# Kernel tuning notes

Hardware: AMD Instinct MI355X
Metric: run time of the kernel (lower is better)

## Reference

```python
"""Hybrid parallel-head-group backbone for a flow-matching generator over latent tokens.

Two trunk layers; each layer = adaLN-modulated RMSNorm -> ONE combined input projection whose
columns are split among three parallel head groups (multi-head latent attention with a
decoupled 2-D axial rotary key, FNet-style 2-D Fourier mixing, short gated depthwise conv),
per-group RMSNorm, concatenation, ONE output projection, gated residual; then an adaLN-modulated
gated ConvFFN (depthwise width-3 conv on the gate branch). Context tokens form an un-noised
prefix processed by the same weights, modulated by c_ctx, reading only context tokens.

Inputs : x (BATCH, SEQ, D_MODEL), c (BATCH, D_MODEL), ctx (BATCH, CTX_LEN, D_MODEL), c_ctx (D_MODEL,)
         plus per-layer parameters stacked on a leading DEPTH axis.
Output : latent stream (BATCH, SEQ, D_MODEL).
"""
import jax, jax.numpy as jnp
from jax import lax

D_MODEL = 1024
BATCH = 8
SEQ = 2048
DEPTH = 2

CTX_LEN = 256
GRID_W = 64
MLA_HEADS = 4
QK_NOPE = 128
QK_ROPE = 64
V_DIM = 128
Q_LORA = 384
KV_LORA = 256
MLA_W = MLA_HEADS * V_DIM
FNET_GROUPS = 4
FNET_W = 256
CONV_W = 256
D_MIX = MLA_W + FNET_W + CONV_W
MLA_IN = Q_LORA + KV_LORA + QK_ROPE
D_IN = MLA_IN + FNET_W + 3 * CONV_W
D_FF = 2816
ROPE_THETA = 10000.0
Q_BLOCK = 128
EPS = 1e-6
SM_SCALE = (QK_NOPE + QK_ROPE) ** -0.5


def rmsnorm(x, g):
    xf = x.astype(jnp.float32)
    y = xf * lax.rsqrt(jnp.mean(xf * xf, axis=-1, keepdims=True) + EPS)
    return (y * g.astype(jnp.float32)).astype(x.dtype)


def modulate(h, shift, scale):
    return h * (1 + scale) + shift


def dwconv3(x, w, b):
    xp = jnp.pad(x, ((0, 0), (1, 1), (0, 0)))
    return xp[:, :-2] * w[0] + xp[:, 1:-1] * w[1] + xp[:, 2:] * w[2] + b


def axial_rope_tables(n_tokens):
    rows = n_tokens // GRID_W
    r = jnp.repeat(jnp.arange(rows), GRID_W).astype(jnp.float32)
    cidx = jnp.tile(jnp.arange(GRID_W), rows).astype(jnp.float32)
    half = QK_ROPE // 2
    inv = ROPE_THETA ** (-jnp.arange(0, half, 2, dtype=jnp.float32) / half)
    ang = jnp.stack([r[:, None] * inv, cidx[:, None] * inv], axis=1)
    return jnp.cos(ang), jnp.sin(ang)


def apply_axial_rope(x, cos, sin):
    shp = x.shape
    xf = x.astype(jnp.float32).reshape(shp[:-1] + (2, 2, QK_ROPE // 4))
    x1, x2 = xf[..., 0, :], xf[..., 1, :]
    out = jnp.stack([x1 * cos - x2 * sin, x1 * sin + x2 * cos], axis=-2)
    return out.reshape(shp).astype(x.dtype)


def mla_project(p, w_uq, q_norm_g, w_ukv, kv_norm_g, rope):
    cq = rmsnorm(p[..., :Q_LORA], q_norm_g)
    ckv = rmsnorm(p[..., Q_LORA:Q_LORA + KV_LORA], kv_norm_g)
    k_rope = p[..., Q_LORA + KV_LORA:]
    q = jnp.einsum('blr,rhd->blhd', cq, w_uq)
    kv = jnp.einsum('blr,rhd->blhd', ckv, w_ukv)
    q_nope, q_rope = q[..., :QK_NOPE], q[..., QK_NOPE:]
    k_nope, v = kv[..., :QK_NOPE], kv[..., QK_NOPE:]
    if rope is not None:
        cos, sin = rope
        q_rope = apply_axial_rope(q_rope, cos[:, None], sin[:, None])
        k_rope = apply_axial_rope(k_rope, cos, sin)
    return q_nope, q_rope, k_nope, k_rope, v


def mla_attend(q_n, q_r, k_n, k_r, v):
    s = (jnp.einsum('bqhd,bkhd->bhqk', q_n, k_n)
         + jnp.einsum('bqhr,bkr->bhqk', q_r, k_r)).astype(jnp.float32) * SM_SCALE
    p = jax.nn.softmax(s, axis=-1).astype(v.dtype)
    return jnp.einsum('bhqk,bkhd->bqhd', p, v)


def mla_attend_blocked(q_n, q_r, k_n, k_r, v):
    B, L, H, _ = q_n.shape
    nb = L // Q_BLOCK
    qn_b = jnp.moveaxis(q_n.reshape(B, nb, Q_BLOCK, H, QK_NOPE), 1, 0)
    qr_b = jnp.moveaxis(q_r.reshape(B, nb, Q_BLOCK, H, QK_ROPE), 1, 0)
    out = lax.map(lambda qs: mla_attend(qs[0], qs[1], k_n, k_r, v), (qn_b, qr_b))
    return jnp.moveaxis(out, 0, 1).reshape(B, L, H * V_DIM)


def fourier_mix(u):
    B, L, _ = u.shape
    ug = u.astype(jnp.float32).reshape(B, L, FNET_GROUPS, FNET_W // FNET_GROUPS)
    y = jnp.fft.fft2(ug, axes=(1, 3), norm='ortho').real
    return y.reshape(B, L, FNET_W).astype(u.dtype)


def short_gated_conv(p, w, b):
    bg, cg, xv = p[..., :CONV_W], p[..., CONV_W:2 * CONV_W], p[..., 2 * CONV_W:]
    return bg * dwconv3(cg * xv, w, b)


def merge_groups(att, p_rest, sconv_w, sconv_b, out_norm_g, w_out):
    y_f = fourier_mix(p_rest[..., :FNET_W])
    y_c = short_gated_conv(p_rest[..., FNET_W:], sconv_w, sconv_b)
    y = jnp.concatenate([rmsnorm(att, out_norm_g[:MLA_W]),
                         rmsnorm(y_f, out_norm_g[MLA_W:MLA_W + FNET_W]),
                         rmsnorm(y_c, out_norm_g[MLA_W + FNET_W:])], axis=-1)
    return y @ w_out


def conv_ffn(x, shift, scale, g, w_up, cw, cb, w_down):
    h = modulate(rmsnorm(x, g), shift, scale)
    u = h @ w_up
    gate = dwconv3(u[..., :D_FF], cw, cb)
    return (jax.nn.silu(gate) * u[..., D_FF:]) @ w_down


def setup_inputs(seed: int = 0) -> dict:
    key = jax.random.key(seed)
    ks = jax.random.split(key, 24)
    f32 = jnp.float32
    nrm = lambda k, shp, s: jax.random.normal(k, shp, f32) * s
    L = DEPTH
    return {
        "x": nrm(ks[0], (BATCH, SEQ, D_MODEL), 1.0),
        "c": nrm(ks[1], (BATCH, D_MODEL), 1.0),
        "ctx": nrm(ks[2], (BATCH, CTX_LEN, D_MODEL), 1.0),
        "c_ctx": nrm(ks[3], (D_MODEL,), 1.0),
        "ada_w": nrm(ks[4], (L, D_MODEL, 6 * D_MODEL), D_MODEL ** -0.5),
        "ada_b": nrm(ks[5], (L, 6 * D_MODEL), 0.02),
        "norm1_g": 1.0 + nrm(ks[6], (L, D_MODEL), 0.02),
        "w_in": nrm(ks[7], (L, D_MODEL, D_IN), D_MODEL ** -0.5),
        "q_norm_g": 1.0 + nrm(ks[8], (L, Q_LORA), 0.02),
        "kv_norm_g": 1.0 + nrm(ks[9], (L, KV_LORA), 0.02),
        "w_uq": nrm(ks[10], (L, Q_LORA, MLA_HEADS, QK_NOPE + QK_ROPE), Q_LORA ** -0.5),
        "w_ukv": nrm(ks[11], (L, KV_LORA, MLA_HEADS, QK_NOPE + V_DIM), KV_LORA ** -0.5),
        "sconv_w": nrm(ks[12], (L, 3, CONV_W), 3 ** -0.5),
        "sconv_b": nrm(ks[13], (L, CONV_W), 0.02),
        "out_norm_g": 1.0 + nrm(ks[14], (L, D_MIX), 0.02),
        "w_out": nrm(ks[15], (L, D_MIX, D_MODEL), D_MIX ** -0.5),
        "norm2_g": 1.0 + nrm(ks[16], (L, D_MODEL), 0.02),
        "w_up": nrm(ks[17], (L, D_MODEL, 2 * D_FF), D_MODEL ** -0.5),
        "ffconv_w": nrm(ks[18], (L, 3, D_FF), 3 ** -0.5),
        "ffconv_b": nrm(ks[19], (L, D_FF), 0.02),
        "w_down": nrm(ks[20], (L, D_FF, D_MODEL), D_FF ** -0.5),
        "final_g": 1.0 + nrm(ks[21], (D_MODEL,), 0.02),
    }


def reference(x, c, ctx, c_ctx, ada_w, ada_b, norm1_g, w_in, q_norm_g, kv_norm_g, w_uq, w_ukv,
              sconv_w, sconv_b, out_norm_g, w_out, norm2_g, w_up, ffconv_w, ffconv_b, w_down,
              final_g):
    B, S, _ = x.shape
    rope = axial_rope_tables(S)
    x_lat, x_ctx = x, ctx
    for l in range(DEPTH):
        last = l == DEPTH - 1
        mod_l = (jax.nn.silu(c) @ ada_w[l] + ada_b[l])[:, None, :]
        mod_c = (jax.nn.silu(c_ctx) @ ada_w[l] + ada_b[l])[None, None, :]
        sh1, sc1, ga1, sh2, sc2, ga2 = jnp.split(mod_l, 6, axis=-1)
        csh1, csc1, cga1, csh2, csc2, cga2 = jnp.split(mod_c, 6, axis=-1)

        p_lat = modulate(rmsnorm(x_lat, norm1_g[l]), sh1, sc1) @ w_in[l]
        p_ctx = modulate(rmsnorm(x_ctx, norm1_g[l]), csh1, csc1) @ w_in[l]
        ql_n, ql_r, kl_n, kl_r, vl = mla_project(p_lat[..., :MLA_IN], w_uq[l], q_norm_g[l],
                                                 w_ukv[l], kv_norm_g[l], rope)
        qc_n, qc_r, kc_n, kc_r, vc = mla_project(p_ctx[..., :MLA_IN], w_uq[l], q_norm_g[l],
                                                 w_ukv[l], kv_norm_g[l], None)
        k_n = jnp.concatenate([kc_n, kl_n], axis=1)
        k_r = jnp.concatenate([kc_r, kl_r], axis=1)
        v = jnp.concatenate([vc, vl], axis=1)
        att_lat = mla_attend_blocked(ql_n, ql_r, k_n, k_r, v)
        y_lat = merge_groups(att_lat, p_lat[..., MLA_IN:], sconv_w[l], sconv_b[l],
                             out_norm_g[l], w_out[l])
        x_lat_new = x_lat + ga1 * y_lat
        if not last:
            att_ctx = mla_attend(qc_n, qc_r, kc_n, kc_r, vc).reshape(B, -1, MLA_W)
            y_ctx = merge_groups(att_ctx, p_ctx[..., MLA_IN:], sconv_w[l], sconv_b[l],
                                 out_norm_g[l], w_out[l])
            x_ctx = x_ctx + cga1 * y_ctx
        x_lat = x_lat_new

        x_lat = x_lat + ga2 * conv_ffn(x_lat, sh2, sc2, norm2_g[l], w_up[l], ffconv_w[l],
                                       ffconv_b[l], w_down[l])
        if not last:
            x_ctx = x_ctx + cga2 * conv_ffn(x_ctx, csh2, csc2, norm2_g[l], w_up[l], ffconv_w[l],
                                            ffconv_b[l], w_down[l])
    return rmsnorm(x_lat, final_g)
```

## Files before the change

### kernel.hip

```cpp
#include <hip/hip_runtime.h>
#include <hip/hip_bf16.h>
#include <cstdio>
#include <cstdint>
#include <cmath>
namespace pg8 {
#define PG8_LAS __attribute__((address_space(3)))
typedef unsigned short bf16_t;
typedef short bf16x8 __attribute__((ext_vector_type(8)));
typedef float f32x4 __attribute__((ext_vector_type(4)));
typedef float f32x2 __attribute__((ext_vector_type(2)));
typedef unsigned u32x4 __attribute__((ext_vector_type(4)));
typedef unsigned u32x2 __attribute__((ext_vector_type(2)));
constexpr int BM = 256, BK = 64, HALF = 128, HTB = HALF * BK * 2  , STAGE_BYTES = 8 * HTB, NXCD = 8, WGM = 8;

__host__ __device__ __forceinline__ int lds_byte(int r, int c) { const int st = (r >> 4) * 2 + (c >> 5), rr = r & 15, cc = c & 31, ob = rr * 64 + cc * 2; return st * 1024 + (ob ^ (((ob >> 9) & 1) << 5)); }
__host__ __device__ __forceinline__ void stage_rc(int b, int& R, int& C) { const int st = b / 1024, sb = b % 1024, swz = sb ^ (((sb >> 9) & 1) << 5); R = (st >> 1) * 16 + swz / 64; C = (st & 1) * 32 + (swz % 64) / 2; }
__host__ __device__ __forceinline__ int perm32(int rho) { const int n = rho >> 4, i = rho & 15; return 8 * (i >> 2) + 4 * n + (i & 3); }

struct Unit { int pm, pn, arow, kofs, kofb, nt, aux; };
struct Gemm { const bf16_t* A; const bf16_t* Bt; int nM, nN, ldb, lda; };

struct StaticOrder {
    int nM, nN, nwg, G, c, ntk;
    __device__ __forceinline__ void init(int nM_, int nN_, int G_, int c_, int K_) { nM = nM_; nN = nN_; nwg = nM * nN; G = G_; c = c_; ntk = K_ / BK; }
// ... 408 lines not shown
                    u32x4 w; w.x = cvt_pk_bf16(v0[0], v0[1]); w.y = cvt_pk_bf16(v0[2], v0[3]); w.z = cvt_pk_bf16(v1[0], v1[1]); w.w = cvt_pk_bf16(v1[2], v1[3]);
                    gst<u32x4>(act, ((unsigned)g * 2816u + (unsigned)gc) * 2u, w); } }
            asm volatile("" ::: "memory");
        }
        asm volatile("s_waitcnt lgkmcnt(0)" ::: "memory"); __builtin_amdgcn_s_barrier(); asm volatile("" ::: "memory");
    }
};
}
namespace att {
using bf16x8 = __attribute__((ext_vector_type(8))) short;
using s16x4  = __attribute__((ext_vector_type(4))) short;
using f32x16 = __attribute__((ext_vector_type(16))) float;
using u32x4  = __attribute__((ext_vector_type(4))) unsigned;
typedef unsigned short bf16_t;
constexpr int NW = 8, QBLK = 32, KVBLK = 64;
constexpr int LDQ = 768, LDK = 768, LDV = 512, LDO = 1024;
constexpr float SCALE = 0.07216878364870322f;
constexpr float THR = 8.f;
constexpr int SHM_V = KVBLK * 128 * 2, SHM_K = KVBLK * 192 * 2;
constexpr int OFF_V = 0, OFF_K = 2 * SHM_V, OFF_WS = 2 * SHM_V + 2 * SHM_K, OFF_QR = OFF_WS + NW * 64 * 4, SHM_ATTN = OFF_QR + NW * 4096;
#define KSWZ(row, colB) ((row) * 384 + ((colB) ^ (((row) & 7) << 4)))
#define SBAR() __builtin_amdgcn_sched_barrier(0)
__device__ __forceinline__ int crow(int r, int hi) { return (r & 3) + 8 * (r >> 2) + 4 * hi; }
__device__ __forceinline__ unsigned cvtpk(float lo, float hi) { unsigned r; asm volatile("v_cvt_pk_bf16_f32 %0, %1, %2" : "=v"(r) : "v"(lo), "v"(hi)); return r; }

__device__ __forceinline__ void partialSM(f32x16& p0, f32x16& p1, float& m_reg, float& mn, float& alpha) {
  constexpr float C = SCALE * 1.4426950408889634f;
  float pmax = p0[0];
#pragma unroll
  for (int r = 1; r < 16; ++r) pmax = fmaxf(pmax, p0[r]);
#pragma unroll
// ... 162 lines not shown
constexpr size_t WS_DFT = 52 * MiB;
constexpr size_t WS_DFTC = 68 * MiB;
constexpr size_t WS_CST = 68 * MiB + 256 * 1024;
constexpr size_t WS_WF = 248 * MiB;
constexpr size_t WS_XCTX = 69 * MiB;
constexpr size_t WS_XN = 77 * MiB;
constexpr size_t WS_Q = WS_XN, WS_YC = WS_XN + 27 * MiB;
constexpr size_t WS_P = 113 * MiB;
constexpr size_t WS_YCAT = WS_P, WS_ACT = WS_P;
constexpr size_t WS_YFP = WS_P + 36 * MiB;
constexpr size_t WS_K = 185 * MiB;
constexpr size_t WS_V = 212 * MiB;
constexpr size_t WS_CPART = 212 * MiB;
constexpr size_t WS_ZT = 230 * MiB;
constexpr size_t WS_ZTC = WS_ZT + 16 * MiB;
constexpr size_t WS_SSX = 250 * MiB;
constexpr size_t WS_PB = 252 * MiB;
constexpr size_t WS_UB = 253 * MiB;
constexpr size_t WS_END = 254 * MiB;
static_assert(WS_WQKV + 2 * WQKV_STRIDE <= WS_WOUT && WS_WOUT + 2 * WOUT_STRIDE <= WS_WUP && WS_WUP + 2 * WUP_STRIDE <= WS_WDOWN && WS_WDOWN + 2 * WDOWN_STRIDE <= WS_DFT, "weights map");
static_assert(WS_SSQ + (size_t)MT * 80 <= WS_WIN && WS_XN + (size_t)MT * DM * 2 <= WS_P && WS_P + (size_t)MT * NIN * 2 <= WS_K && WS_K + (size_t)MT * 768 * 2 <= WS_V && WS_V + (size_t)MT * 512 * 2 <= WS_ZT, "activation map");
static_assert(WS_ACT + (size_t)MT * FF * 2 <= WS_V && WS_YC + (size_t)MT * 256 * 2 <= WS_P, "overlay map");
constexpr int CW_BAR = 4096;

constexpr int RING_OFF = 0, RING_BYTES = 131072;
constexpr int LDSCTL_OFF = RING_BYTES, MISC_OFF = LDSCTL_OFF + 320, PTR_OFF = LDSCTL_OFF + 512, EPIX_OFF = LDSCTL_OFF + 1024;
constexpr int LDS_BYTES = 163840;
static_assert(EPIX_OFF + 6400 * 4 <= LDS_BYTES, "LDS map");

#define GAS __attribute__((address_space(1)))
// ... 133 lines not shown
            for (int e = 0; e < 4; ++e) { float v = acc[r][e]; v += __shfl_xor(v, 16); v += __shfl_xor(v, 32); if (kr == 0) RED[(F.wave * 9 + r) * 64 + 4 * cl + e] = v; }
        __syncthreads();
        for (int i = F.tid; i < 576; i += 512) { const int r = i >> 6, col = i & 63; float s = 0.f;
#pragma unroll
            for (int w = 0; w < 8; ++w) s += RED[(w * 9 + r) * 64 + col];
            MOD[(size_t)(l * 9 + r) * 6144 + 64 * cb + col] = s + inptr(F, I_ADAB)[l * 6144 + 64 * cb + col]; }
        __syncthreads();
    }
    if (F.bx == 255 % F.G && defer == 0) {
        float* RC = (float*)(ws + WS_ROPE); float* RS = RC + 1024;
        for (int idx = F.tid; idx < 1024; idx += 512) { const int pos = idx >> 4, i = idx & 15; const float inv = powf(10000.0f, -(float)(2 * i) / 32.0f); const float ang = (float)pos * inv; RC[idx] = cosf(ang); RS[idx] = sinf(ang); }
    }
    LAS float* scr = (LAS float*)(F.lds + F.wave * 16384);
    constexpr int I_WINA = 22 * 16, I_WINB = 24 * 16, I_PAD = 8, I_FOLD = 64, I_UQ = 6 * 24, I_UKV = 4 * 32, I_OUT = 16 * 32, I_UP = 16 * 176, I_DOWN = 44 * 32;
    constexpr int PER_LAYER = I_WINA + I_WINB + I_PAD + I_FOLD + I_UQ + I_UKV + I_OUT + I_UP + I_DOWN;
    constexpr int I_DFT = 2048, I_DFTC = 256, I_CST = 512;
    constexpr int NITEMS = 2 * PER_LAYER + I_DFT + I_DFTC + I_CST;
    for (int it = gw; it < NITEMS; it += NGW) {
        int r = it;
        { int cat = 2; if (r < 2 * PER_LAYER) { const int q = r % PER_LAYER;
              cat = q < I_WINA + I_WINB + I_PAD ? 1 : q < I_WINA + I_WINB + I_PAD + I_FOLD ? 3 : q < I_WINA + I_WINB + I_PAD + I_FOLD + I_UQ + I_UKV + I_OUT ? 4 : q < PER_LAYER - I_DOWN ? 5 : 6; }
          if (!((sub >> cat) & 1)) continue;
          const int dcls = (r < 2 * PER_LAYER && cat >= 4) ? (r < PER_LAYER ? 1 : 2) : 0; if (dcls != defer) continue; }
        if (r < 2 * PER_LAYER) {
            const int l = r / PER_LAYER; r -= l * PER_LAYER;
            bf16* WinT = (bf16*)(ws + WS_WIN + l * WIN_STRIDE);
            const float* win = inptr(F, I_WIN) + (size_t)l * 1024 * 1728;
            if (r < I_WINA) { const int kb = r / 22, nb = r % 22; tr_item(win, 1728, 64 * kb, 32 * nb, WinT, 1024, 32 * nb, nullptr, scr, F.lane); continue; } r -= I_WINA;
            if (r < I_WINB) { const int kb = r / 24, nb = r % 24; tr_item(win, 1728, 64 * kb, 960 + 32 * nb, WinT, 1024, 1280 + 32 * nb, nullptr, scr, F.lane); continue; } r -= I_WINB;
            if (r < I_PAD) { const v4u z = {0u, 0u, 0u, 0u};
#pragma unroll
                for (int j = 0; j < 16; ++j) { const int q = j * 64 + F.lane; *(GAS v4u*)(WinT + (size_t)(704 + 8 * r + (q >> 7)) * 1024 + (q & 127) * 8) = z; } continue; } r -= I_PAD;
            if (r < I_FOLD) { bf16* WF = (bf16*)(ws + WS_WF) + (size_t)l * 1024 * 256;
#pragma unroll 4
                for (int i = 0; i < 16; ++i) { const int k = 16 * r + i; const f32x4 v = *(const GAS f32x4*)(win + (size_t)k * 1728 + 704 + 4 * F.lane);
                    v2u o; o.x = pk2(v[0], v[1]); o.y = pk2(v[2], v[3]); *(GAS v2u*)(WF + (size_t)k * 256 + 4 * F.lane) = o; } continue; } r -= I_FOLD;
            if (r < I_UQ) { const int kb = r / 24, nb = r % 24; tr_item(inptr(F, I_WUQ) + (size_t)l * 384 * 768, 768, 64 * kb, 32 * nb, (bf16*)(ws + WS_WQKV + l * WQKV_STRIDE), 384, 32 * nb, inptr(F, I_QNG) + l * 384, scr, F.lane, (nb % 6) >= 4); continue; } r -= I_UQ;
            if (r < I_UKV) { const int kb = r / 32, nb = r % 32; tr_item(inptr(F, I_WUKV) + (size_t)l * 256 * 1024, 1024, 64 * kb, 32 * nb, (bf16*)(ws + WS_WQKV + l * WQKV_STRIDE) + (size_t)768 * 384, 384, 32 * nb, inptr(F, I_KVNG) + l * 256, scr, F.lane); continue; } r -= I_UKV;
            if (r < I_OUT) { const int kb = r / 32, nb = r % 32; tr_item(inptr(F, I_WOUT) + (size_t)l * 1024 * 1024, 1024, 64 * kb, 32 * nb, (bf16*)(ws + WS_WOUT + l * WOUT_STRIDE), 1024, 32 * nb, inptr(F, I_ONG) + l * 1024, scr, F.lane); continue; } r -= I_OUT;
            if (r < I_UP) { const int kb = r / 176, nb = r % 176;
                const int j = nb >> 3, h = (nb >> 2) & 1, q = nb & 3;
                tr_item(inptr(F, I_WUP) + (size_t)l * 1024 * NUP, NUP, 64 * kb, h * FF + 128 * j + 32 * q, (bf16*)(ws + WS_WUP + l * WUP_STRIDE), 1024, 32 * nb, nullptr, scr, F.lane); continue; } r -= I_UP;
            { const int kb = r / 32, nb = r % 32; tr_item(inptr(F, I_WDOWN) + (size_t)l * FF * 1024, 1024, 64 * kb, 32 * nb, (bf16*)(ws + WS_WDOWN + l * WDOWN_STRIDE), FF, 32 * nb, nullptr, scr, F.lane); continue; }
        }
        r -= 2 * PER_LAYER;
        if (r < I_DFT) { const int k1 = r; bf16* D = (bf16*)(ws + WS_DFT) + (size_t)k1 * 4096;
#pragma unroll
            for (int j = 0; j < 8; ++j) { const int n0 = 512 * j + 8 * F.lane; float v[8];
#pragma unroll
                for (int e = 0; e < 8; ++e) { const int n = n0 + e, n1 = n & 2047; const float x = (float)((k1 * n1) & 2047) * (1.0f / 1024.0f); v[e] = (n < 2048) ? cospif(x) : -sinpif(x); }
                v4u o; o.x = pk2(v[0], v[1]); o.y = pk2(v[2], v[3]); o.z = pk2(v[4], v[5]); o.w = pk2(v[6], v[7]); *(GAS v4u*)(D + n0) = o; }
            continue; }
        r -= I_DFT;
        if (r >= I_DFTC) { r -= I_DFTC;
            const int sn = r >> 8, g = (r >> 6) & 3, k2 = r & 63; float v[4];
#pragma unroll
            for (int e = 0; e < 4; ++e) { const int j = 4 * F.lane + e; const float x = (float)((k2 * (j & 63)) & 63) * (1.0f / 32.0f); v[e] = ((j >> 6) == g) ? (sn ? sinpif(x) : cospif(x)) : 0.0f; }
            v2u o; o.x = pk2(v[0], v[1]); o.y = pk2(v[2], v[3]); *(GAS v2u*)((bf16*)(ws + WS_CST) + (size_t)r * 256 + 4 * F.lane) = o; continue; }
        { const int k1 = r; bf16* D = (bf16*)(ws + WS_DFTC) + (size_t)k1 * 512; const int n0 = 8 * F.lane; float v[8];
#pragma unroll
            for (int e = 0; e < 8; ++e) { const int n = n0 + e, n1 = n & 255; const float x = (float)((k1 * n1) & 255) * (1.0f / 128.0f); v[e] = (n < 256) ? cospif(x) : -sinpif(x); }
            v4u o; o.x = pk2(v[0], v[1]); o.y = pk2(v[2], v[3]); o.z = pk2(v[4], v[5]); o.w = pk2(v[6], v[7]); *(GAS v4u*)(D + n0) = o; }
    }
}

__device__ __forceinline__ void bias_item(const bf16* WT, int n, const float* mod  , int shofs, float* out, int N, int lane) {
// ... 67 lines not shown
            if (t > 0) { cg0 = *(const GAS v2u*)(pr - NIN + 1536 + c); xv0 = *(const GAS v2u*)(pr - NIN + 1792 + c); }
            if (t < L - 1) { cg2 = *(const GAS v2u*)(pr + NIN + 1536 + c); xv2 = *(const GAS v2u*)(pr + NIN + 1792 + c); }
            const f32x4 w0 = *(const f32x4*)(scw + c), w1 = *(const f32x4*)(scw + 256 + c), w2 = *(const f32x4*)(scw + 512 + c), bb = *(const f32x4*)(scb + c);
            float y[4];
#pragma unroll
            for (int e = 0; e < 4; ++e) { const unsigned sh = (e & 1) * 16; const unsigned m = 0xffffu;
                const unsigned b_ = ((e < 2 ? bgv.x : bgv.y) >> sh) & m;
                const unsigned c0_ = ((e < 2 ? cg0.x : cg0.y) >> sh) & m, x0_ = ((e < 2 ? xv0.x : xv0.y) >> sh) & m;
                const unsigned c1_ = ((e < 2 ? cg1.x : cg1.y) >> sh) & m, x1_ = ((e < 2 ? xv1.x : xv1.y) >> sh) & m;
                const unsigned c2_ = ((e < 2 ? cg2.x : cg2.y) >> sh) & m, x2_ = ((e < 2 ? xv2.x : xv2.y) >> sh) & m;
                const float u0 = bf2f(c0_) * bf2f(x0_), u1 = bf2f(c1_) * bf2f(x1_), u2 = bf2f(c2_) * bf2f(x2_);
                y[e] = bf2f(b_) * (w0[e] * u0 + w1[e] * u1 + w2[e] * u2 + bb[e]); }
            v2u o; o.x = pk2(y[0], y[1]); o.y = pk2(y[2], y[3]); *(GAS v2u*)(YC + (size_t)row * 256 + c) = o; }
    }
}
__device__ __forceinline__ void zt_phase(Frame& F, int l) {
    const bf16* P = (const bf16*)(F.ws + WS_P);
    LAS bf16* T = (LAS bf16*)(F.lds + F.wave * 16384);
    const int gw = F.vcu * NWAVES + F.wave, NGW = F.G * NWAVES;
    const int nitems = 2048 + (l == 0 ? 256 : 0);
    for (int it = gw; it < nitems; it += NGW) {
        const bool lat = it < 2048; const int r = lat ? it : it - 2048;
        const int pb = r >> 3, cb = r & 7;
        const int row0 = (lat ? 0 : MLAT) + 64 * pb; const int L = lat ? SL : CL;
        const int b = lat ? (pb >> 5) : (pb >> 2); const int n0 = (64 * pb) & (L - 1);
        bf16* ZT = lat ? (bf16*)(F.ws + WS_ZT) : (bf16*)(F.ws + WS_ZTC);
#pragma unroll
        for (int i = 0; i < 8; ++i) { const int pos = 8 * i + (F.lane >> 3), ch = F.lane & 7;
            const v4u v = *(const GAS v4u*)(P + (size_t)(row0 + pos) * NIN + 768 + 64 * cb + 8 * ch);
            LAS unsigned* d = (LAS unsigned*)(T + pos * 66 + 8 * ch); d[0] = v.x; d[1] = v.y; d[2] = v.z; d[3] = v.w; }
        LDS_WAIT(); asm volatile("" ::: "memory");
        const int sn = cb >> 2;
#pragma unroll
        for (int j = 0; j < 8; ++j) { const int chl = 8 * j + (F.lane >> 3), pc = F.lane & 7;
            unsigned e[8];
#pragma unroll
            for (int q = 0; q < 8; ++q) e[q] = T[(8 * pc + q) * 66 + chl];
            v4u o; o.x = e[0] | (e[1] << 16); o.y = e[2] | (e[3] << 16); o.z = e[4] | (e[5] << 16); o.w = e[6] | (e[7] << 16);
            const int chg = 64 * (cb & 3) + chl;
            *(GAS v4u*)(ZT + ((size_t)(b * 256 + chg) * 2 + sn) * L + n0 + 8 * pc) = o; }
        LDS_WAIT(); asm volatile("" ::: "memory");
    }
}
__device__ __forceinline__ void ycat_norm_phase(Frame& F, int nrows) {
    bf16* Y = (bf16*)(F.ws + WS_YCAT); const bf16* YC = (const bf16*)F.out + (size_t)MT * 768; const bf16* YFP = (const bf16*)(F.ws + WS_YFP);
    const int gw = F.vcu * NWAVES + F.wave, NGW = F.G * NWAVES;
    constexpr int R = 2;
    for (int row0 = gw; row0 < nrows; row0 += R * NGW) {
        v4u a[R]; v2u c[R]; v2u f[R][4];
#pragma unroll
        for (int q = 0; q < R; ++q) { const int row = row0 + q * NGW; if (row < nrows) { a[q] = *(const GAS v4u*)(Y + (size_t)row * 1024 + 8 * F.lane); c[q] = *(const GAS v2u*)(YC + (size_t)row * 256 + 4 * F.lane);
            const bool lat = row < MLAT;
#pragma unroll
            for (int s = 0; s < 4; ++s) f[q][s] = (s == 0 || lat) ? *(const GAS v2u*)(YFP + ((size_t)s * MT + row) * 256 + 4 * F.lane) : (v2u){0u, 0u}; } }
#pragma unroll
        for (int q = 0; q < R; ++q) { const int row = row0 + q * NGW; if (row < nrows) { bf16* yr = Y + (size_t)row * 1024;
            float av[8], fv[4] = {0.f, 0.f, 0.f, 0.f}, cv[4];
#pragma unroll
            for (int s = 0; s < 4; ++s) { fv[0] += bf2f(f[q][s].x & 0xffffu); fv[1] += bf2f(f[q][s].x >> 16); fv[2] += bf2f(f[q][s].y & 0xffffu); fv[3] += bf2f(f[q][s].y >> 16); }
            av[0] = bf2f(a[q].x & 0xffffu); av[1] = bf2f(a[q].x >> 16); av[2] = bf2f(a[q].y & 0xffffu); av[3] = bf2f(a[q].y >> 16); av[4] = bf2f(a[q].z & 0xffffu); av[5] = bf2f(a[q].z >> 16); av[6] = bf2f(a[q].w & 0xffffu); av[7] = bf2f(a[q].w >> 16);
            cv[0] = bf2f(c[q].x & 0xffffu); cv[1] = bf2f(c[q].x >> 16); cv[2] = bf2f(c[q].y & 0xffffu); cv[3] = bf2f(c[q].y >> 16);
            float sa = 0.f, sf = 0.f, sc = 0.f;
#pragma unroll
            for (int e = 0; e < 8; ++e) sa += av[e] * av[e];
#pragma unroll
            for (int e = 0; e < 4; ++e) { sf += fv[e] * fv[e]; sc += cv[e] * cv[e]; }
            const float ra = 1.0f / sqrtf(wave_sum(sa) * (1.0f / 512.0f) + EPS), rf = 1.0f / sqrtf(wave_sum(sf) * (1.0f / 256.0f) + EPS), rc = 1.0f / sqrtf(wave_sum(sc) * (1.0f / 256.0f) + EPS);
            v4u oa; oa.x = pk2(av[0] * ra, av[1] * ra); oa.y = pk2(av[2] * ra, av[3] * ra); oa.z = pk2(av[4] * ra, av[5] * ra); oa.w = pk2(av[6] * ra, av[7] * ra);
            v2u of; of.x = pk2(fv[0] * rf, fv[1] * rf); of.y = pk2(fv[2] * rf, fv[3] * rf);
            v2u oc; oc.x = pk2(cv[0] * rc, cv[1] * rc); oc.y = pk2(cv[2] * rc, cv[3] * rc);
            *(GAS v4u*)(yr + 8 * F.lane) = oa; *(GAS v2u*)(yr + 512 + 4 * F.lane) = of; *(GAS v2u*)(yr + 768 + 4 * F.lane) = oc; } }
    }
}
__device__ __forceinline__ void ctx_combine_phase(Frame& F, const float* base, const float* gp_g, int gp_ofs, int gate_ofs, const float* gn_g, const float* gn_mod, int gn_ofs, int nsl) {
// ... 97 lines not shown
    if (F.tid == 0) { LAS unsigned long long* T = (LAS unsigned long long*)(F.lds + PTR_OFF);
#pragma unroll
        for (int i = 0; i < 22; ++i) T[i] = (unsigned long long)args.in[i]; }
    __syncthreads();
    XcdBarrier bar; bar.bar = (unsigned*)(F.ws + WS_CTL) + CW_BAR; bar.x = 0; bar.st = nullptr;
    if (!MK_SPLIT) bar = xcd_barrier_post((unsigned*)(F.ws + WS_CTL) + CW_BAR, F.MISC + 8);

#define MOD ((float*)(ws + WS_MOD))
#define SSQ ((float*)(ws + WS_SSQ))
#define XN ((bf16*)(ws + WS_XN))
#define P ((bf16*)(ws + WS_P))
#define Qb ((bf16*)F.out)
#define Kb ((bf16*)(ws + WS_K))
#define Vb ((bf16*)(ws + WS_V))
#define YCAT ((bf16*)(ws + WS_YCAT))
#define ACT ((bf16*)(ws + WS_ACT))
#define XCTX ((bf16*)(ws + WS_XCTX))
#define XBL ((bf16*)F.out + (size_t)MLAT * DM)
#define XFIN ((bf16*)(ws + WS_XN))
    LAS unsigned char* ring = F.lds + RING_OFF;

    const int ph_lo = args.ph_lo, ph_hi = args.ph_hi;
#define PHASE(k) (ph_lo <= (k) && (k) < ph_hi)
#define SEAM(k) do { if (PHASE(k) && PHASE((k) + 1)) xcd_barrier(bar); } while (0)
#ifndef P0SUB
#define P0SUB 0xFF
#endif
#ifndef UPPROBE
#define UPPROBE 0
#endif
// ... 25 lines not shown
        SEAM(pb + 1);
        if (PHASE(pb + 2)) for (int rep_ = 0; rep_ < (((pb + 2) == RPT_PH) ? 2 : 1); ++rep_) { if (rep_) xcd_barrier(bar); RELANE();
            if (PHON(3)) {
                if (SUBON(0)) { pg8::Gemm g{P, (const bf16*)(ws + WS_WQKV + l * WQKV_STRIDE), 72, 7, 384, NIN}; QkvOrder S; S.G = F.G; S.c = F.vcu; S.nq = 3 * nMall;
                  pg8::EpiQKV E{Qb, Kb, Vb, SSQ, (const float*)(ws + WS_ROPE), (const float*)(ws + WS_ROPE) + 1024, (LAS float*)(F.lds + EPIX_OFF)};
                  pg8::gemm_phase(ring, g, S, E); }
                if (SUBON(2)) qkv_rows_phase(F, l);
                if (SUBON(3)) zt_phase(F, l);
                } }
        SEAM(pb + 2);
        if (PHASE(pb + 3)) for (int rep_ = 0; rep_ < (((pb + 3) == RPT_PH) ? 2 : 1); ++rep_) { if (rep_) xcd_barrier(bar); RELANE();
            if (PHON(4)) {
                const int NU = 256 + (l == 0 ? 32 : 0);
                for (int u = F.vcu; u < NU; u += F.G) {
                    if (u < 256) { const int bh = u >> 3, qb = u & 7, b = bh >> 2, h = bh & 3; const long q0 = (long)b * SL + qb * 256;
                        att::attn_unit(Qb + q0 * 768 + 192 * h, Kb + 192 * h, Vb + 128 * h, YCAT + q0 * 1024 + 128 * h, MLAT + CL * b, 4, SL * b, 36, F.ldsg);
                    } else { const int cu = u - 256, b = cu >> 2, h = cu & 3; const long q0 = MLAT + (long)CL * b;
                        att::attn_unit(Qb + q0 * 768 + 192 * h, Kb + 192 * h, Vb + 128 * h, YCAT + q0 * 1024 + 128 * h, (int)q0, 4, 0, 4, F.ldsg); }
                }
                { pg8::Gemm g{(const bf16*)(ws + WS_DFT), (const bf16*)(ws + WS_ZT), 8, 8, 4096, 4096}; FnetOrder S; S.G = F.G; S.c = F.vcu;
                  pg8::EpiFnet E{(bf16*)(ws + WS_YFP), 0, SL, 0.0027621358640099515f, (unsigned)(MT * 256)};
                  pg8::gemm_phase(ring, g, S, E); }
                if (l == 0) { pg8::Gemm g{(const bf16*)(ws + WS_DFTC), (const bf16*)(ws + WS_ZTC), 1, 8, 512, 512}; pg8::StaticOrder S; S.init(1, 8, F.G, (F.bx + 128) % F.G, 512);
                  pg8::EpiFnet E{(bf16*)(ws + WS_YFP), MLAT, CL, 0.0078125f, (unsigned)(MT * 256)};
                  pg8::gemm_phase(ring, g, S, E); } } }
        SEAM(pb + 3);
        if (PHASE(pb + 4)) for (int rep_ = 0; rep_ < (((pb + 4) == RPT_PH) ? 2 : 1); ++rep_) { if (rep_) xcd_barrier(bar); RELANE();
            if (PHON(5)) ycat_norm_phase(F, nMall * 256); }
        SEAM(pb + 4);
        if (PHASE(pb + 5)) for (int rep_ = 0; rep_ < (((pb + 5) == RPT_PH) ? 2 : 1); ++rep_) { if (rep_) xcd_barrier(bar); RELANE();
            if (PHON(6)) { pg8::Gemm g{YCAT, (const bf16*)(ws + WS_WOUT + l * WOUT_STRIDE), nMall, 4, 1024, 1024}; pg8::StaticOrder S; S.init(nMall, 4, F.G, F.bx, 1024);
                if (l == 0) { SliceOrder0 S0; S0.init(64, 4, F.G, F.bx, 1024); S0.nsl = 4; pg8::Gemm g0{YCAT, (const bf16*)(ws + WS_WOUT), 64, 4, 1024, 1024};
                    pg8::EpiRes<true> E{inptr(F, I_X), inptr(F, I_CTX), XN, MOD, 2048, nullptr, nullptr, 0, inptr(F, I_N2G), MOD, 4096, (float*)(ws + WS_SSX), rep_ ? 0.f : 1.f, (bf16*)(ws + WS_CPART)};
                    pg8::gemm_phase(ring, g0, S0, E);
                    RELANE(); { int nb = 128; nb = nb > F.G ? F.G : nb; const bool all = (nb == F.G); if (rep_ == 0 && (all || F.bx >= nb)) { const int rk = all ? F.bx : F.bx - nb, n = all ? F.G : F.G - nb; bias_phase(F, 2, rk * NWAVES + F.wave, n * NWAVES); } }
                    xcd_barrier(bar); RELANE();
                    ctx_combine_phase(F, inptr(F, I_CTX), nullptr, 0, 2048, inptr(F, I_N2G), MOD + 8 * 6144, 4096, 4); }
                else { pg8::EpiRes<false> E{nullptr, nullptr, XN, MOD + (size_t)9 * 6144, 2048, inptr(F, I_N1G) + DM, MOD + (size_t)9 * 6144, 1024, inptr(F, I_N2G) + DM, MOD + (size_t)9 * 6144, 4096, (float*)(ws + WS_SSX), rep_ ? 0.f : 1.f, nullptr};
                    pg8::gemm_phase(ring, g, S, E); } } }
// ... 21 lines not shown
                    pg8::gemm_phase(ring, g, S, E); } } }
        SEAM(pb + 8);
    }
    if (PHASE(NPH - 1)) for (int rep_ = 0; rep_ < (((NPH - 1) == RPT_PH) ? 2 : 1); ++rep_) { if (rep_) xcd_barrier(bar); RELANE(); if (PHON(10)) final_norm_phase(F, XN, inptr(F, I_FING)); }
#undef PHASE
#undef SEAM
#undef RELANE
#undef MOD
#undef SSQ
#undef XN
#undef P
#undef Qb
#undef Kb
#undef Vb
#undef YCAT
#undef ACT
#undef XCTX
#undef XBL
#undef XFIN
}

extern "C" void kernel_launch(void* const* d_in, const int* in_sizes, int n_in, void* d_out, int out_size, void* d_ws, size_t ws_size, hipStream_t stream) {
    static int grid = 0;
    if (grid == 0) {
        if (n_in != 22 || out_size != MLAT * DM || ws_size < WS_END) { fprintf(stderr, "kernel_launch: unexpected shapes (n_in %d out %d ws %zu)\n", n_in, out_size, ws_size); grid = -1; return; }
        int dev = 0, cus = 0;
        if (hipGetDevice(&dev) != hipSuccess || hipDeviceGetAttribute(&cus, hipDeviceAttributeMultiprocessorCount, dev) != hipSuccess) { grid = -1; return; }
        if (hipFuncSetAttribute((const void*)mk_fwd, hipFuncAttributeMaxDynamicSharedMemorySize, LDS_BYTES) != hipSuccess) { fprintf(stderr, "kernel_launch: hipFuncSetAttribute failed\n"); grid = -1; return; }
        int per_cu = 0;
        if (hipOccupancyMaxActiveBlocksPerMultiprocessor(&per_cu, (const void*)mk_fwd, NWAVES * 64, LDS_BYTES) != hipSuccess || per_cu < 1) fprintf(stderr, "kernel_launch: occupancy query says %d\n", per_cu);
// ... 18 lines not shown
```

Measured before the change: 1.486 ms.

## Replace dense 2048-point DFT GEMM with two-stage MFMA FFT for latent FNet

The latent-token Fourier mixing used a dense 2048x4096 DFT-matrix GEMM plus a transpose pass and split partial outputs summed later. It now uses a Cooley-Tukey style factorization (64-point and 32-point DFT stages with twiddles) done per batch/column-block with MFMA in LDS, writing a single result buffer. Attention output is also redirected to a separate compact buffer. This cuts the FLOPs and the DFT table setup, but adds extra bf16 rounding between stages and more LDS traffic.

```diff
diff --git a/kernel.hip b/kernel.hip
--- a/kernel.hip
+++ b/kernel.hip
@@ -446,7 +446,7 @@
 using u32x4  = __attribute__((ext_vector_type(4))) unsigned;
 typedef unsigned short bf16_t;
 constexpr int NW = 8, QBLK = 32, KVBLK = 64;
-constexpr int LDQ = 768, LDK = 768, LDV = 512, LDO = 1024;
+constexpr int LDQ = 768, LDK = 768, LDV = 512, LDO = 512;
 constexpr float SCALE = 0.07216878364870322f;
 constexpr float THR = 8.f;
 constexpr int SHM_V = KVBLK * 128 * 2, SHM_K = KVBLK * 192 * 2;
@@ -639,6 +639,9 @@
 constexpr size_t WS_CPART = 212 * MiB;
 constexpr size_t WS_ZT = 230 * MiB;
 constexpr size_t WS_ZTC = WS_ZT + 16 * MiB;
+constexpr size_t WS_YF = WS_ZT;
+constexpr size_t WS_FTAB = WS_DFT;
+constexpr size_t OUT_ATT = 36 * MiB;
 constexpr size_t WS_SSX = 250 * MiB;
 constexpr size_t WS_PB = 252 * MiB;
 constexpr size_t WS_UB = 253 * MiB;
@@ -802,7 +805,7 @@
     LAS float* scr = (LAS float*)(F.lds + F.wave * 16384);
     constexpr int I_WINA = 22 * 16, I_WINB = 24 * 16, I_PAD = 8, I_FOLD = 64, I_UQ = 6 * 24, I_UKV = 4 * 32, I_OUT = 16 * 32, I_UP = 16 * 176, I_DOWN = 44 * 32;
     constexpr int PER_LAYER = I_WINA + I_WINB + I_PAD + I_FOLD + I_UQ + I_UKV + I_OUT + I_UP + I_DOWN;
-    constexpr int I_DFT = 2048, I_DFTC = 256, I_CST = 512;
+    constexpr int I_DFT = 224, I_DFTC = 256, I_CST = 512;
     constexpr int NITEMS = 2 * PER_LAYER + I_DFT + I_DFTC + I_CST;
     for (int it = gw; it < NITEMS; it += NGW) {
         int r = it;
@@ -832,12 +835,16 @@
             { const int kb = r / 32, nb = r % 32; tr_item(inptr(F, I_WDOWN) + (size_t)l * FF * 1024, 1024, 64 * kb, 32 * nb, (bf16*)(ws + WS_WDOWN + l * WDOWN_STRIDE), FF, 32 * nb, nullptr, scr, F.lane); continue; }
         }
         r -= 2 * PER_LAYER;
-        if (r < I_DFT) { const int k1 = r; bf16* D = (bf16*)(ws + WS_DFT) + (size_t)k1 * 4096;
-#pragma unroll
-            for (int j = 0; j < 8; ++j) { const int n0 = 512 * j + 8 * F.lane; float v[8];
-#pragma unroll
-                for (int e = 0; e < 8; ++e) { const int n = n0 + e, n1 = n & 2047; const float x = (float)((k1 * n1) & 2047) * (1.0f / 1024.0f); v[e] = (n < 2048) ? cospif(x) : -sinpif(x); }
-                v4u o; o.x = pk2(v[0], v[1]); o.y = pk2(v[2], v[3]); o.z = pk2(v[4], v[5]); o.w = pk2(v[6], v[7]); *(GAS v4u*)(D + n0) = o; }
+        if (r < I_DFT) {
+            if (r < 128) { const int ro = r >> 6, c = r & 63; bf16* D = (bf16*)(ws + WS_FTAB) + (size_t)r * 128; float v[2];
+#pragma unroll
+                for (int e = 0; e < 2; ++e) { const int k = 2 * F.lane + e, ri = k >> 6, s = k & 63; const float x = (float)((c * s) & 63) * (1.0f / 32.0f); const float C = cospif(x), S = sinpif(x);
+                    v[e] = (ro == ri) ? C : (ro == 0 ? -S : S); }
+                *(GAS unsigned*)(D + 2 * F.lane) = pk2(v[0], v[1]); continue; }
+            if (r < 160) { const int a = r - 128, ro = F.lane >> 5, rr = F.lane & 31; const float x = (float)((a * rr) & 31) * (1.0f / 16.0f); const float v = ro ? -sinpif(x) : cospif(x);
+                *(GAS unsigned short*)((bf16*)(ws + WS_FTAB + 32768) + (size_t)a * 64 + F.lane) = (unsigned short)(pk2(v, 0.f) & 0xffffu); continue; }
+            { const int c = r - 160; if (F.lane < 32) { const float x = (float)(c * F.lane) * (1.0f / 1024.0f); pg8::f32x2 t; t.x = cospif(x); t.y = sinpif(x);
+                *(GAS pg8::f32x2*)((float*)(ws + WS_FTAB + 40960) + (size_t)(c * 32 + F.lane) * 2) = t; } }
             continue; }
         r -= I_DFT;
         if (r >= I_DFTC) { r -= I_DFTC;
@@ -935,13 +942,80 @@
             v2u o; o.x = pk2(y[0], y[1]); o.y = pk2(y[2], y[3]); *(GAS v2u*)(YC + (size_t)row * 256 + c) = o; }
     }
 }
+__device__ __forceinline__ void fnet_fft_unit(Frame& F, int b, int jb) {
+    int tid = threadIdx.x; asm volatile("" : "+v"(tid));
+    const int w = tid >> 6, l = tid & 63, l15 = l & 15, lq = l >> 4;
+    const bf16* P = (const bf16*)(F.ws + WS_P); bf16* YF = (bf16*)(F.ws + WS_YF);
+    const bf16* A1g = (const bf16*)(F.ws + WS_FTAB); const bf16* W2g = (const bf16*)(F.ws + WS_FTAB + 32768); const float* TWg = (const float*)(F.ws + WS_FTAB + 40960);
+    LAS unsigned char* B1 = F.lds; LAS unsigned char* A1 = F.lds + 69632;
+#pragma unroll
+    for (int i = 0; i < 4; ++i) { const int idx = tid + 512 * i, row = idx >> 4, ch = idx & 15; const v4u v = *(const GAS v4u*)(A1g + row * 128 + ch * 8); *(LAS v4u*)(A1 + row * 272 + ch * 16) = v; }
+    { v4u z[8];
+#pragma unroll
+      for (int it = 0; it < 8; ++it) { const int pr = w * 8 + it, r = pr >> 1, ri = pr & 1; z[it] = *(const GAS v4u*)(P + (size_t)(b * SL + r + 32 * l) * NIN + 768 + ri * 256 + jb * 8); }
+#pragma unroll
+      for (int it = 0; it < 8; ++it) { const int pr = w * 8 + it, r = pr >> 1, ri = pr & 1; LAS unsigned char* d = B1 + (r * 8) * 272 + (ri * 64 + l) * 2;
+          *(LAS unsigned short*)(d + 0 * 272) = (unsigned short)(z[it].x & 0xffffu); *(LAS unsigned short*)(d + 1 * 272) = (unsigned short)(z[it].x >> 16);
+          *(LAS unsigned short*)(d + 2 * 272) = (unsigned short)(z[it].y & 0xffffu); *(LAS unsigned short*)(d + 3 * 272) = (unsigned short)(z[it].y >> 16);
+          *(LAS unsigned short*)(d + 4 * 272) = (unsigned short)(z[it].z & 0xffffu); *(LAS unsigned short*)(d + 5 * 272) = (unsigned short)(z[it].z >> 16);
+          *(LAS unsigned short*)(d + 6 * 272) = (unsigned short)(z[it].w & 0xffffu); *(LAS unsigned short*)(d + 7 * 272) = (unsigned short)(z[it].w >> 16); } }
+    pg8::bf16x8 w2[2][2];
+#pragma unroll
+    for (int ab = 0; ab < 2; ++ab)
+#pragma unroll
+        for (int ks = 0; ks < 2; ++ks) w2[ab][ks] = *(const GAS pg8::bf16x8*)(W2g + (ab * 16 + l15) * 64 + ks * 32 + 8 * lq);
+    __syncthreads();
+    f32x4 acc[8][2];
+#pragma unroll
+    for (int mb = 0; mb < 8; ++mb) { acc[mb][0] = (f32x4){0.f, 0.f, 0.f, 0.f}; acc[mb][1] = (f32x4){0.f, 0.f, 0.f, 0.f}; }
+#pragma unroll
+    for (int ks = 0; ks < 4; ++ks) {
+        const pg8::bf16x8 b0 = *(const LAS pg8::bf16x8*)(B1 + ((2 * w + 0) * 16 + l15) * 272 + ks * 64 + lq * 16);
+        const pg8::bf16x8 b1 = *(const LAS pg8::bf16x8*)(B1 + ((2 * w + 1) * 16 + l15) * 272 + ks * 64 + lq * 16);
+#pragma unroll
+        for (int mb = 0; mb < 8; ++mb) { const pg8::bf16x8 af = *(const LAS pg8::bf16x8*)(A1 + (mb * 16 + l15) * 272 + ks * 64 + lq * 16);
+            acc[mb][0] = __builtin_amdgcn_mfma_f32_16x16x32_bf16(af, b0, acc[mb][0], 0, 0, 0);
+            acc[mb][1] = __builtin_amdgcn_mfma_f32_16x16x32_bf16(af, b1, acc[mb][1], 0, 0, 0); } }
+    __syncthreads();
+    LAS unsigned char* B2 = F.lds;
+    { const int j = l & 7, rl = (l >> 3) & 1;
+#pragma unroll
+      for (int mbp = 0; mbp < 4; ++mbp)
+#pragma unroll
+        for (int nbl = 0; nbl < 2; ++nbl) { const int r = (2 * w + nbl) * 2 + rl;
+#pragma unroll
+            for (int i = 0; i < 4; ++i) { const int c = mbp * 16 + 4 * lq + i;
+                const pg8::f32x2 t = *(const GAS pg8::f32x2*)(TWg + (c * 32 + r) * 2);
+                const float ar = acc[mbp][nbl][i], ai = acc[mbp + 4][nbl][i];
+                const unsigned pk = pk2(ar * t.x - ai * t.y, ar * t.y + ai * t.x);
+                LAS unsigned char* d = B2 + (c * 8 + j) * 144 + r * 2;
+                *(LAS unsigned short*)d = (unsigned short)(pk & 0xffffu); *(LAS unsigned short*)(d + 64) = (unsigned short)(pk >> 16); } } }
+    __syncthreads();
+    f32x4 y[4][2];
+#pragma unroll
+    for (int nbp = 0; nbp < 4; ++nbp) { y[nbp][0] = (f32x4){0.f, 0.f, 0.f, 0.f}; y[nbp][1] = (f32x4){0.f, 0.f, 0.f, 0.f}; }
+#pragma unroll
+    for (int nbp = 0; nbp < 4; ++nbp)
+#pragma unroll
+        for (int ks = 0; ks < 2; ++ks) { const pg8::bf16x8 af = *(const LAS pg8::bf16x8*)(B2 + ((4 * w + nbp) * 16 + l15) * 144 + ks * 64 + lq * 16);
+            y[nbp][0] = __builtin_amdgcn_mfma_f32_16x16x32_bf16(af, w2[0][ks], y[nbp][0], 0, 0, 0);
+            y[nbp][1] = __builtin_amdgcn_mfma_f32_16x16x32_bf16(af, w2[1][ks], y[nbp][1], 0, 0, 0); }
+    constexpr float SC = 0.0027621358640099515f;
+#pragma unroll
+    for (int nbp = 0; nbp < 4; ++nbp)
+#pragma unroll
+        for (int ab = 0; ab < 2; ++ab) { const int c = (4 * w + nbp) * 2 + (lq >> 1), a = ab * 16 + l15, p = 64 * a + c;
+            v2u o; o.x = pk2(y[nbp][ab][0] * SC, y[nbp][ab][1] * SC); o.y = pk2(y[nbp][ab][2] * SC, y[nbp][ab][3] * SC);
+            *(GAS v2u*)(YF + (size_t)(b * SL + p) * 256 + jb * 8 + 4 * (lq & 1)) = o; }
+    __syncthreads();
+}
 __device__ __forceinline__ void zt_phase(Frame& F, int l) {
     const bf16* P = (const bf16*)(F.ws + WS_P);
     LAS bf16* T = (LAS bf16*)(F.lds + F.wave * 16384);
     const int gw = F.vcu * NWAVES + F.wave, NGW = F.G * NWAVES;
-    const int nitems = 2048 + (l == 0 ? 256 : 0);
+    const int nitems = (l == 0 ? 256 : 0);
     for (int it = gw; it < nitems; it += NGW) {
-        const bool lat = it < 2048; const int r = lat ? it : it - 2048;
+        const bool lat = false; const int r = it;
         const int pb = r >> 3, cb = r & 7;
         const int row0 = (lat ? 0 : MLAT) + 64 * pb; const int L = lat ? SL : CL;
         const int b = lat ? (pb >> 5) : (pb >> 2); const int n0 = (64 * pb) & (L - 1);
@@ -964,21 +1038,18 @@
     }
 }
 __device__ __forceinline__ void ycat_norm_phase(Frame& F, int nrows) {
-    bf16* Y = (bf16*)(F.ws + WS_YCAT); const bf16* YC = (const bf16*)F.out + (size_t)MT * 768; const bf16* YFP = (const bf16*)(F.ws + WS_YFP);
+    bf16* Y = (bf16*)(F.ws + WS_YCAT); const bf16* YC = (const bf16*)F.out + (size_t)MT * 768; const bf16* YF = (const bf16*)(F.ws + WS_YF); const bf16* AT = (const bf16*)((const char*)F.out + OUT_ATT);
     const int gw = F.vcu * NWAVES + F.wave, NGW = F.G * NWAVES;
     constexpr int R = 2;
     for (int row0 = gw; row0 < nrows; row0 += R * NGW) {
-        v4u a[R]; v2u c[R]; v2u f[R][4];
-#pragma unroll
-        for (int q = 0; q < R; ++q) { const int row = row0 + q * NGW; if (row < nrows) { a[q] = *(const GAS v4u*)(Y + (size_t)row * 1024 + 8 * F.lane); c[q] = *(const GAS v2u*)(YC + (size_t)row * 256 + 4 * F.lane);
-            const bool lat = row < MLAT;
-#pragma unroll
-            for (int s = 0; s < 4; ++s) f[q][s] = (s == 0 || lat) ? *(const GAS v2u*)(YFP + ((size_t)s * MT + row) * 256 + 4 * F.lane) : (v2u){0u, 0u}; } }
+        v4u a[R]; v2u c[R]; v2u f[R];
+#pragma unroll
+        for (int q = 0; q < R; ++q) { const int row = row0 + q * NGW; if (row < nrows) { a[q] = *(const GAS v4u*)(AT + (size_t)row * 512 + 8 * F.lane); c[q] = *(const GAS v2u*)(YC + (size_t)row * 256 + 4 * F.lane);
+            f[q] = *(const GAS v2u*)(YF + (size_t)row * 256 + 4 * F.lane); } }
 #pragma unroll
         for (int q = 0; q < R; ++q) { const int row = row0 + q * NGW; if (row < nrows) { bf16* yr = Y + (size_t)row * 1024;
-            float av[8], fv[4] = {0.f, 0.f, 0.f, 0.f}, cv[4];
-#pragma unroll
-            for (int s = 0; s < 4; ++s) { fv[0] += bf2f(f[q][s].x & 0xffffu); fv[1] += bf2f(f[q][s].x >> 16); fv[2] += bf2f(f[q][s].y & 0xffffu); fv[3] += bf2f(f[q][s].y >> 16); }
+            float av[8], fv[4], cv[4];
+            fv[0] = bf2f(f[q].x & 0xffffu); fv[1] = bf2f(f[q].x >> 16); fv[2] = bf2f(f[q].y & 0xffffu); fv[3] = bf2f(f[q].y >> 16);
             av[0] = bf2f(a[q].x & 0xffffu); av[1] = bf2f(a[q].x >> 16); av[2] = bf2f(a[q].y & 0xffffu); av[3] = bf2f(a[q].y >> 16); av[4] = bf2f(a[q].z & 0xffffu); av[5] = bf2f(a[q].z >> 16); av[6] = bf2f(a[q].w & 0xffffu); av[7] = bf2f(a[q].w >> 16);
             cv[0] = bf2f(c[q].x & 0xffffu); cv[1] = bf2f(c[q].x >> 16); cv[2] = bf2f(c[q].y & 0xffffu); cv[3] = bf2f(c[q].y >> 16);
             float sa = 0.f, sf = 0.f, sc = 0.f;
@@ -1106,6 +1177,7 @@
 #define Kb ((bf16*)(ws + WS_K))
 #define Vb ((bf16*)(ws + WS_V))
 #define YCAT ((bf16*)(ws + WS_YCAT))
+#define ATTO ((bf16*)((char*)F.out + OUT_ATT))
 #define ACT ((bf16*)(ws + WS_ACT))
 #define XCTX ((bf16*)(ws + WS_XCTX))
 #define XBL ((bf16*)F.out + (size_t)MLAT * DM)
@@ -1161,15 +1233,14 @@
                 const int NU = 256 + (l == 0 ? 32 : 0);
                 for (int u = F.vcu; u < NU; u += F.G) {
                     if (u < 256) { const int bh = u >> 3, qb = u & 7, b = bh >> 2, h = bh & 3; const long q0 = (long)b * SL + qb * 256;
-                        att::attn_unit(Qb + q0 * 768 + 192 * h, Kb + 192 * h, Vb + 128 * h, YCAT + q0 * 1024 + 128 * h, MLAT + CL * b, 4, SL * b, 36, F.ldsg);
+                        att::attn_unit(Qb + q0 * 768 + 192 * h, Kb + 192 * h, Vb + 128 * h, ATTO + q0 * 512 + 128 * h, MLAT + CL * b, 4, SL * b, 36, F.ldsg);
                     } else { const int cu = u - 256, b = cu >> 2, h = cu & 3; const long q0 = MLAT + (long)CL * b;
-                        att::attn_unit(Qb + q0 * 768 + 192 * h, Kb + 192 * h, Vb + 128 * h, YCAT + q0 * 1024 + 128 * h, (int)q0, 4, 0, 4, F.ldsg); }
+                        att::attn_unit(Qb + q0 * 768 + 192 * h, Kb + 192 * h, Vb + 128 * h, ATTO + q0 * 512 + 128 * h, (int)q0, 4, 0, 4, F.ldsg); }
                 }
-                { pg8::Gemm g{(const bf16*)(ws + WS_DFT), (const bf16*)(ws + WS_ZT), 8, 8, 4096, 4096}; FnetOrder S; S.G = F.G; S.c = F.vcu;
-                  pg8::EpiFnet E{(bf16*)(ws + WS_YFP), 0, SL, 0.0027621358640099515f, (unsigned)(MT * 256)};
-                  pg8::gemm_phase(ring, g, S, E); }
+                RELANE(); for (int u = F.vcu; u < 256; u += F.G) fnet_fft_unit(F, u >> 5, u & 31);
+                RELANE();
                 if (l == 0) { pg8::Gemm g{(const bf16*)(ws + WS_DFTC), (const bf16*)(ws + WS_ZTC), 1, 8, 512, 512}; pg8::StaticOrder S; S.init(1, 8, F.G, (F.bx + 128) % F.G, 512);
-                  pg8::EpiFnet E{(bf16*)(ws + WS_YFP), MLAT, CL, 0.0078125f, (unsigned)(MT * 256)};
+                  pg8::EpiFnet E{(bf16*)(ws + WS_YF), MLAT, CL, 0.0078125f, (unsigned)(MT * 256)};
                   pg8::gemm_phase(ring, g, S, E); } } }
         SEAM(pb + 3);
         if (PHASE(pb + 4)) for (int rep_ = 0; rep_ < (((pb + 4) == RPT_PH) ? 2 : 1); ++rep_) { if (rep_) xcd_barrier(bar); RELANE();
@@ -1221,6 +1292,7 @@
 #undef Kb
 #undef Vb
 #undef YCAT
+#undef ATTO
 #undef ACT
 #undef XCTX
 #undef XBL
```

Result: faster. 1.432 ms (-3.6%).
